# Performance work log

Hardware: AMD Instinct MI355X
Metric: run time of the kernel (lower is better)

## Reference

```python
"""One layer of a hybrid bidirectional encoder trunk (parallel head groups, Hymba-style),
applied with the same weights to two request groups.

Inputs:  x_prompt (BATCH, SEQ, D_MODEL), x_sample (DEC_BATCH, DEC_SEQ, D_MODEL),
         mem_prompt (BATCH, MEM_TOKENS, D_MODEL), mem_sample (DEC_BATCH, MEM_TOKENS, D_MODEL),
         plus layer weights stacked over DEPTH.
Outputs: (y_prompt (BATCH, SEQ, D_MODEL), y_sample (DEC_BATCH, DEC_SEQ, D_MODEL)).

Per layer:
  h = x + W_out [ NA(q_a,k_a,v_a) || DiffAttn(rope(q_b), rope(k_b), v_b) ],  [q_a..v_b] = RMSNorm(x) W_in
  h = h + MemCrossAttn(RMSNorm(h), RMSNorm(mem))
  h = h + SwiGLU(RMSNorm(h))
followed by one final RMSNorm.
"""
import math
import jax, jax.numpy as jnp
from jax import lax
import numpy as np

D_MODEL = 2048
BATCH = 2
SEQ = 16384
DEPTH = 1
DEC_BATCH = 4
DEC_SEQ = 4096

GRID_W = 64
NA_HEADS = 8
NA_HD = 128
NA_WIN_ROWS = 8
NA_WIN_COLS = 16
DIFF_HEADS = 8
DIFF_DK = 64
DIFF_DV = 2 * DIFF_DK
Q_BLOCK = 128
ROPE_THETA = 10000.0
MEM_TOKENS = 256
MEM_HEADS = 4
MEM_HD = D_MODEL // MEM_HEADS
D_FF = ((8 * D_MODEL // 3 + 255) // 256) * 256
NA_W = NA_HEADS * NA_HD
DIFF_QK_W = DIFF_HEADS * 2 * DIFF_DK
DIFF_V_W = DIFF_HEADS * DIFF_DV
MIX_W = NA_W + DIFF_V_W
IN_W = 3 * NA_W + 2 * DIFF_QK_W + DIFF_V_W
RMS_EPS = 1e-6
SUBLN_EPS = 1e-5


def rms_norm(x, g, eps=RMS_EPS):
    xf = x.astype(jnp.float32)
    y = xf * lax.rsqrt(jnp.mean(xf * xf, axis=-1, keepdims=True) + eps)
    return (y * g.astype(jnp.float32)).astype(x.dtype)


def rotary_tables(T):
    inv = 1.0 / (ROPE_THETA ** (jnp.arange(0, DIFF_DK, 2, dtype=jnp.float32) / DIFF_DK))
    ang = jnp.arange(T, dtype=jnp.float32)[:, None] * inv[None, :]
    ang = jnp.concatenate([ang, ang], axis=-1)
    return jnp.cos(ang), jnp.sin(ang)


def apply_rope(x, cos, sin):
    c = cos[None, :, None, None, :]
    s = sin[None, :, None, None, :]
    xf = x.astype(jnp.float32)
    x1, x2 = jnp.split(xf, 2, axis=-1)
    rot = jnp.concatenate([-x2, x1], axis=-1)
    return (xf * c + rot * s).astype(x.dtype)


def neighbourhood_attention(q, k, v, rpb):
    """2-D neighbourhood attention. q,k,v: (B, T, NA_HEADS, NA_HD); rpb: (NA_HEADS, 2*NA_WIN_ROWS-1, 2*NA_WIN_COLS-1)."""
    B, T = q.shape[0], q.shape[1]
    rows = T // GRID_W
    wr = min(NA_WIN_ROWS, rows)
    q4 = q.reshape(B, rows, GRID_W, NA_HEADS, NA_HD)
    k4 = k.reshape(B, rows, GRID_W, NA_HEADS, NA_HD)
    v4 = v.reshape(B, rows, GRID_W, NA_HEADS, NA_HD)
    col_start = np.clip(np.arange(GRID_W) - NA_WIN_COLS // 2, 0, GRID_W - NA_WIN_COLS)
    col_idx = col_start[:, None] + np.arange(NA_WIN_COLS)[None, :]
    dc_idx = col_idx - np.arange(GRID_W)[:, None] + (NA_WIN_COLS - 1)
    scale = NA_HD ** -0.5

    def row_block(r):
        rs = jnp.clip(r - wr // 2, 0, rows - wr)
        q_r = lax.dynamic_index_in_dim(q4, r, axis=1, keepdims=False)
        k_rows = lax.dynamic_slice_in_dim(k4, rs, wr, axis=1)
        v_rows = lax.dynamic_slice_in_dim(v4, rs, wr, axis=1)
        k_win = k_rows[:, :, col_idx]
        v_win = v_rows[:, :, col_idx]
        dr_idx = rs + jnp.arange(wr) - r + (NA_WIN_ROWS - 1)
        bias = rpb[:, dr_idx[None, :, None], dc_idx[:, None, :]]
        s = jnp.einsum('bchd,bicjhd->bhcij', q_r, k_win).astype(jnp.float32) * scale
        s = s + bias.astype(jnp.float32)[None]
        p = jax.nn.softmax(s.reshape(B, NA_HEADS, GRID_W, wr * NA_WIN_COLS), axis=-1)
        p = p.reshape(B, NA_HEADS, GRID_W, wr, NA_WIN_COLS).astype(v.dtype)
        return jnp.einsum('bhcij,bicjhd->bchd', p, v_win)

    out = lax.map(row_block, jnp.arange(rows, dtype=jnp.int32))
    return out.transpose(1, 0, 2, 3, 4).reshape(B, T, NA_W)


def differential_attention(q, k, v, lam, g_subln, lam_init):
    """q,k: (B, T, H, 2, DIFF_DK) (already rotated); v: (B, T, H, DIFF_DV)."""
    B, T = q.shape[0], q.shape[1]
    nblk = T // Q_BLOCK
    scale = DIFF_DK ** -0.5
    qb = q.reshape(B, nblk, Q_BLOCK, DIFF_HEADS, 2, DIFF_DK).transpose(1, 0, 2, 3, 4, 5)

    def q_block(qi):
        s = jnp.einsum('bqhsd,bkhsd->bhsqk', qi, k).astype(jnp.float32) * scale
        p = jax.nn.softmax(s, axis=-1)
        a = (p[:, :, 0] - lam * p[:, :, 1]).astype(v.dtype)
        return jnp.einsum('bhqk,bkhd->bqhd', a, v)

    o = lax.map(q_block, qb).transpose(1, 0, 2, 3, 4).reshape(B, T, DIFF_HEADS, DIFF_DV)
    o = rms_norm(o, g_subln, eps=SUBLN_EPS) * (1.0 - lam_init)
    return o.reshape(B, T, DIFF_V_W)


def memory_cross_attention(h, mem, g_x, g_mem, w_mq, w_mkv, w_mo):
    B, T = h.shape[0], h.shape[1]
    M = mem.shape[1]
    hn = rms_norm(h, g_x)
    mn = rms_norm(mem, g_mem)
    q = (hn @ w_mq).reshape(B, T, MEM_HEADS, MEM_HD)
    kv = mn @ w_mkv
    k = kv[..., :D_MODEL].reshape(B, M, MEM_HEADS, MEM_HD)
    v = kv[..., D_MODEL:].reshape(B, M, MEM_HEADS, MEM_HD)
    s = jnp.einsum('bqhd,bkhd->bhqk', q, k).astype(jnp.float32) * (MEM_HD ** -0.5)
    p = jax.nn.softmax(s, axis=-1).astype(v.dtype)
    o = jnp.einsum('bhqk,bkhd->bqhd', p, v).reshape(B, T, D_MODEL)
    return o @ w_mo


def swiglu_ffn(h, g_ffn, w_gate_up, w_down):
    hn = rms_norm(h, g_ffn)
    gu = hn @ w_gate_up
    gate, up = gu[..., :D_FF], gu[..., D_FF:]
    return (jax.nn.silu(gate) * up) @ w_down


def encoder_trunk(x, mem, g_mix, w_in, rpb, lam_q1, lam_k1, lam_q2, lam_k2, g_subln, w_out,
                  g_xattn, g_mem, w_mq, w_mkv, w_mo, g_ffn, w_gate_up, w_down, g_final):
    B, T = x.shape[0], x.shape[1]
    cos, sin = rotary_tables(T)
    splits = [NA_W, 2 * NA_W, 3 * NA_W, 3 * NA_W + DIFF_QK_W, 3 * NA_W + 2 * DIFF_QK_W]
    for l in range(DEPTH):
        lam_init = 0.8 - 0.6 * math.exp(-0.3 * l)
        xn = rms_norm(x, g_mix[l])
        proj = xn @ w_in[l]
        na_q, na_k, na_v, df_q, df_k, df_v = jnp.split(proj, splits, axis=-1)
        na_o = neighbourhood_attention(
            na_q.reshape(B, T, NA_HEADS, NA_HD),
            na_k.reshape(B, T, NA_HEADS, NA_HD),
            na_v.reshape(B, T, NA_HEADS, NA_HD), rpb[l])
        df_q = apply_rope(df_q.reshape(B, T, DIFF_HEADS, 2, DIFF_DK), cos, sin)
        df_k = apply_rope(df_k.reshape(B, T, DIFF_HEADS, 2, DIFF_DK), cos, sin)
        lam = (jnp.exp(jnp.sum(lam_q1[l].astype(jnp.float32) * lam_k1[l].astype(jnp.float32)))
               - jnp.exp(jnp.sum(lam_q2[l].astype(jnp.float32) * lam_k2[l].astype(jnp.float32)))
               + lam_init)
        df_o = differential_attention(df_q, df_k, df_v.reshape(B, T, DIFF_HEADS, DIFF_DV),
                                      lam, g_subln[l], lam_init)
        x = x + jnp.concatenate([na_o, df_o], axis=-1) @ w_out[l]
        x = x + memory_cross_attention(x, mem, g_xattn[l], g_mem[l], w_mq[l], w_mkv[l], w_mo[l])
        x = x + swiglu_ffn(x, g_ffn[l], w_gate_up[l], w_down[l])
    return rms_norm(x, g_final)


def setup_inputs(seed: int = 0) -> dict:
    key = jax.random.key(seed)
    ks = jax.random.split(key, 24)
    f32 = jnp.float32

    def w(k, shape, fan_in):
        return jax.random.normal(k, shape, f32) * (fan_in ** -0.5)

    def gain(k, shape):
        return 1.0 + 0.01 * jax.random.normal(k, shape, f32)

    return {
        "x_prompt": jax.random.normal(ks[0], (BATCH, SEQ, D_MODEL), f32),
        "x_sample": jax.random.normal(ks[1], (DEC_BATCH, DEC_SEQ, D_MODEL), f32),
        "mem_prompt": jax.random.normal(ks[2], (BATCH, MEM_TOKENS, D_MODEL), f32),
        "mem_sample": jax.random.normal(ks[3], (DEC_BATCH, MEM_TOKENS, D_MODEL), f32),
        "g_mix": gain(ks[4], (DEPTH, D_MODEL)),
        "w_in": w(ks[5], (DEPTH, D_MODEL, IN_W), D_MODEL),
        "rpb": 0.1 * jax.random.normal(ks[6], (DEPTH, NA_HEADS, 2 * NA_WIN_ROWS - 1, 2 * NA_WIN_COLS - 1), f32),
        "lam_q1": 0.1 * jax.random.normal(ks[7], (DEPTH, DIFF_DK), f32),
        "lam_k1": 0.1 * jax.random.normal(ks[8], (DEPTH, DIFF_DK), f32),
        "lam_q2": 0.1 * jax.random.normal(ks[9], (DEPTH, DIFF_DK), f32),
        "lam_k2": 0.1 * jax.random.normal(ks[10], (DEPTH, DIFF_DK), f32),
        "g_subln": gain(ks[11], (DEPTH, DIFF_DV)),
        "w_out": w(ks[12], (DEPTH, MIX_W, D_MODEL), MIX_W),
        "g_xattn": gain(ks[13], (DEPTH, D_MODEL)),
        "g_mem": gain(ks[14], (DEPTH, D_MODEL)),
        "w_mq": w(ks[15], (DEPTH, D_MODEL, D_MODEL), D_MODEL),
        "w_mkv": w(ks[16], (DEPTH, D_MODEL, 2 * D_MODEL), D_MODEL),
        "w_mo": w(ks[17], (DEPTH, D_MODEL, D_MODEL), D_MODEL),
        "g_ffn": gain(ks[18], (DEPTH, D_MODEL)),
        "w_gate_up": w(ks[19], (DEPTH, D_MODEL, 2 * D_FF), D_MODEL),
        "w_down": w(ks[20], (DEPTH, D_FF, D_MODEL), D_FF),
        "g_final": gain(ks[21], (D_MODEL,)),
    }


def reference(x_prompt, x_sample, mem_prompt, mem_sample, g_mix, w_in, rpb, lam_q1, lam_k1,
              lam_q2, lam_k2, g_subln, w_out, g_xattn, g_mem, w_mq, w_mkv, w_mo, g_ffn,
              w_gate_up, w_down, g_final):
    y_prompt = encoder_trunk(x_prompt, mem_prompt, g_mix, w_in, rpb, lam_q1, lam_k1, lam_q2, lam_k2,
                             g_subln, w_out, g_xattn, g_mem, w_mq, w_mkv, w_mo, g_ffn,
                             w_gate_up, w_down, g_final)
    y_sample = encoder_trunk(x_sample, mem_sample, g_mix, w_in, rpb, lam_q1, lam_k1, lam_q2, lam_k2,
                             g_subln, w_out, g_xattn, g_mem, w_mq, w_mkv, w_mo, g_ffn,
                             w_gate_up, w_down, g_final)
    return (y_prompt, y_sample)
```

## Files before the change

kernel.hip:

```cpp
#include <hip/hip_runtime.h>
#include <hip/hip_cooperative_groups.h>
#include <cstdio>
#include <cstdint>
namespace cg = cooperative_groups;

#ifndef MK_MULTI
#define MK_MULTI 0
#endif

#define LAS __attribute__((address_space(3)))
typedef unsigned short bf16_t;
typedef short bf16x8 __attribute__((ext_vector_type(8)));
typedef short s16x4 __attribute__((ext_vector_type(4)));
typedef float f32x2 __attribute__((ext_vector_type(2)));
typedef float f32x4 __attribute__((ext_vector_type(4)));
typedef float f32x16 __attribute__((ext_vector_type(16)));
typedef unsigned u32x2 __attribute__((ext_vector_type(2)));
typedef unsigned u32x4 __attribute__((ext_vector_type(4)));

constexpr int DM = 2048, TP = 16384, TS = 4096, NP = 2 * TP, NS = 4 * TS, MT = NP + NS;
constexpr int INW = 6144, DFF = 5632, NGU = 2 * DFF, MEMT = 256, NMEM = 6 * MEMT, NSW = 1024;
constexpr float RMS_EPS = 1e-6f, SUBLN_EPS = 1e-5f, LOG2E = 1.4426950408889634f;
constexpr float NA_QS = 0.08838834764831845f * LOG2E, DF_QS = 0.125f * LOG2E, MEM_QS = 0.04419417382415922f * LOG2E;
constexpr float LAM_INIT = 0.2f;
// ... 248 lines not shown
    __device__ __forceinline__ void operator()(AccRef acc, const Unit& u, int wr, int wc, int fr, int fq) const {
        const int zz = u.z % 24, b = zz >> 2, h = zz & 3; bf16_t* base; int ldc; float sc;
        if (u.z < 24) { base = wqk + ((size_t)(b * 1024 + h * 256)) * DM + u.pn * BM; ldc = DM; sc = MEM_QS; }
        else { base = wvo + ((size_t)(b * 2048 + u.pm * BM)) * NSW + h * 256; ldc = NSW; sc = 1.0f; }
        base += wc * 32 + 8 * fq;
#pragma unroll
        for (int ai = 0; ai < 2; ++ai)
#pragma unroll
            for (int m = 0; m < 4; ++m) { bf16_t* rowp = base + (size_t)(wr * 64 + fr + ai * HALF + m * 16) * ldc;
#pragma unroll
                for (int bj = 0; bj < 2; ++bj) { const f32x4 v0 = acc[ai][bj][m][0] * sc, v1 = acc[ai][bj][m][1] * sc; u32x4 w;
                    w.x = cvt_pk_bf16(v0[0], v0[1]); w.y = cvt_pk_bf16(v0[2], v0[3]); w.z = cvt_pk_bf16(v1[0], v1[1]); w.w = cvt_pk_bf16(v1[2], v1[3]);
                    *(u32x4*)(rowp + bj * HALF) = w; } }
    }
};
__device__ __forceinline__ float row_rs4(const float* ss, int row, int fq) {
    const f32x4* p = (const f32x4*)(ss + (size_t)row * 32 + fq * 8); const f32x4 a = p[0], b = p[1];
    float s = ((a[0] + a[1]) + (a[2] + a[3])) + ((b[0] + b[1]) + (b[2] + b[3]));
    s += __shfl_xor(s, 16); s += __shfl_xor(s, 32);
    return __builtin_amdgcn_rsqf(s * (1.0f / DM) + RMS_EPS);
}
struct EpiResid {
    static constexpr bool PERM = false;
    const float* basef; const bf16_t* baseb; bf16_t* ob; int ldo; float* ss;
    __device__ __forceinline__ void operator()(AccRef acc, const Unit& u, int wr, int wc, int fr, int fq) const {
        const int col0 = u.pn * BM + wc * 32 + 4 * fq;
#pragma unroll
        for (int ai = 0; ai < 2; ++ai)
#pragma unroll
            for (int m = 0; m < 4; ++m) { const int row = u.pm * BM + ai * HALF + wr * 64 + m * 16 + fr; const size_t off = (size_t)row * DM + col0; bf16_t* orow = ob + (size_t)row * ldo + col0; float q = 0.f;
#pragma unroll
                for (int bj = 0; bj < 2; ++bj)
#pragma unroll
                    for (int n = 0; n < 2; ++n) { const int o2 = bj * HALF + n * 16; f32x4 bv;
                        if (baseb) { const u32x2 w = *(const u32x2*)(baseb + off + o2); bv = (f32x4){__uint_as_float(w.x << 16), __uint_as_float(w.x & 0xffff0000u), __uint_as_float(w.y << 16), __uint_as_float(w.y & 0xffff0000u)}; }
                        else bv = *(const f32x4*)(basef + off + o2);
                        const f32x4 o = bv + acc[ai][bj][m][n]; q += (o[0] * o[0] + o[1] * o[1]) + (o[2] * o[2] + o[3] * o[3]);
                        u32x2 w2; w2.x = cvt_pk_bf16(o[0], o[1]); w2.y = cvt_pk_bf16(o[2], o[3]); *(u32x2*)(orow + o2) = w2; }
                q += __shfl_xor(q, 16); q += __shfl_xor(q, 32);
                if (fq == 0) ss[(size_t)row * 32 + u.pn * 4 + wc] = q; }
    }
};
struct EpiX { static constexpr bool PERM = false; const float* xp; const float* xs; bf16_t* ob; float* ss;
    __device__ __forceinline__ void operator()(AccRef acc, const Unit& u, int wr, int wc, int fr, int fq) const {
        const float* base = (u.pm < NP / 256) ? xp : xs - (size_t)NP * DM; EpiResid E{base, nullptr, ob, DM, ss}; E(acc, u, wr, wc, fr, fq); } };
struct EpiS {
    static constexpr bool PERM = false;
    float* S; const float* ss;
    __device__ __forceinline__ void operator()(AccRef acc, const Unit& u, int wr, int wc, int fr, int fq) const {
        const int col0 = u.pn * BM + wc * 32 + 4 * fq;
#pragma unroll
        for (int ai = 0; ai < 2; ++ai)
#pragma unroll
            for (int m = 0; m < 4; ++m) { const int row = u.pm * BM + ai * HALF + wr * 64 + m * 16 + fr; const float rr = row_rs4(ss, row, fq); float* rowp = S + (size_t)row * NSW + col0;
#pragma unroll
                for (int bj = 0; bj < 2; ++bj)
#pragma unroll
                    for (int n = 0; n < 2; ++n) *(f32x4*)(rowp + bj * HALF + n * 16) = acc[ai][bj][m][n] * rr; }
    }
};
struct EpiGU {
    static constexpr bool PERM = true;
    bf16_t* act; const float* ss;
    __device__ __forceinline__ void operator()(AccRef acc, const Unit& u, int wr, int wc, int fr, int fq) const {
        bf16_t* base = act + u.pn * HALF + wc * 32 + 8 * fq;
#pragma unroll
        for (int ai = 0; ai < 2; ++ai)
#pragma unroll
            for (int m = 0; m < 4; ++m) { const int row = u.pm * BM + ai * HALF + wr * 64 + m * 16 + fr; const float rr = row_rs4(ss, row, fq); float o[8];
#pragma unroll
                for (int n = 0; n < 2; ++n)
#pragma unroll
                    for (int e = 0; e < 4; ++e) { const float g = acc[ai][0][m][n][e] * rr, up = acc[ai][1][m][n][e] * rr;
                        o[n * 4 + e] = g * __builtin_amdgcn_rcpf(1.0f + __builtin_amdgcn_exp2f(-g * LOG2E)) * up; }
                u32x4 w; w.x = cvt_pk_bf16(o[0], o[1]); w.y = cvt_pk_bf16(o[2], o[3]); w.z = cvt_pk_bf16(o[4], o[5]); w.w = cvt_pk_bf16(o[6], o[7]);
                *(u32x4*)(base + (size_t)row * DFF) = w; }
    }
};
}

namespace att {
#define SBAR() __builtin_amdgcn_sched_barrier(0)
constexpr float THR = 8.0f;
constexpr int SHM_V = 16384, SHM_K = 16384, OFF_K = 2 * SHM_V, OFF_WS = OFF_K + 2 * SHM_K, OFF_RPB = OFF_WS + 8 * 256, OFF_STG = OFF_RPB + 2048, OFF_END = OFF_STG + 8 * 8192;
constexpr int DF_R = 5, DF_D = 4;
constexpr int DF_K = DF_R * SHM_V, DF_KSZ = 8192, DF_WS = DF_K + DF_R * DF_KSZ, DF_STG = 0  , DF_END = DF_WS + 8 * 256;
static_assert(8 * 8192 <= DF_K, "output stage fits inside the V ring");
static_assert(DF_END <= 147456 && OFF_END <= 147456, "attention LDS maps fit the dynamic LDS allocation");
__device__ __forceinline__ int crow(int r, int hi) { return (r & 3) + 8 * (r >> 2) + 4 * hi; }
#define KSWZ128(row, colB) ((row) * 256 + ((colB) ^ (((row) & 7) << 4)))
#define KSWZ64(row, colB) ((row) * 128 + ((colB) ^ ((((row) >> 1) & 7) << 4)))
__device__ __forceinline__ int v_st(int k, int c) { const int kk = (k & ~0xC) | ((k & 4) << 1) | ((k & 8) >> 1); return ((kk >> 3) * 4 + (c >> 5)) * 512 + ((kk & 7) * 32 + (c & 31)) * 2; }
__device__ __forceinline__ int v_rd_base(int lane) { return ((lane & 3) << 3) | (((lane >> 2) & 3) << 6) | (((lane >> 4) & 1) << 5) | (((lane >> 5) & 1) << 8); }
constexpr int v_rd_off(int d0, int ks, int half) { return d0 * 512 + ks * 4096 + half * 2048; }
template <int OFF> __device__ __forceinline__ s16x4 tr_read(int vb) { s16x4 r; asm volatile("ds_read_b64_tr_b16 %0, %1 offset:%2" : "=&v"(r) : "v"(vb), "i"(OFF) : "memory"); return r; }
template <int D0> __device__ __forceinline__ void pv_one(f32x16& od, int vb, bf16x8 pa0, bf16x8 pa1, bf16x8 pa2, bf16x8 pa3) {
    const s16x4 l0 = tr_read<v_rd_off(D0, 0, 0)>(vb), h0 = tr_read<v_rd_off(D0, 0, 1)>(vb), l1 = tr_read<v_rd_off(D0, 1, 0)>(vb), h1 = tr_read<v_rd_off(D0, 1, 1)>(vb);
    const s16x4 l2 = tr_read<v_rd_off(D0, 2, 0)>(vb), h2 = tr_read<v_rd_off(D0, 2, 1)>(vb), l3 = tr_read<v_rd_off(D0, 3, 0)>(vb), h3 = tr_read<v_rd_off(D0, 3, 1)>(vb);
    asm volatile("s_waitcnt lgkmcnt(0)" ::: "memory"); SBAR();
#define PK(L, H) (bf16x8){L[0], L[1], L[2], L[3], H[0], H[1], H[2], H[3]}
    od = __builtin_amdgcn_mfma_f32_32x32x16_bf16(pa0, PK(l0, h0), od, 0, 0, 0);
    od = __builtin_amdgcn_mfma_f32_32x32x16_bf16(pa1, PK(l1, h1), od, 0, 0, 0);
    od = __builtin_amdgcn_mfma_f32_32x32x16_bf16(pa2, PK(l2, h2), od, 0, 0, 0);
    od = __builtin_amdgcn_mfma_f32_32x32x16_bf16(pa3, PK(l3, h3), od, 0, 0, 0);
#undef PK
}
template <int D0> __device__ __forceinline__ void pv_rd(s16x4 (&L)[4], s16x4 (&H)[4], int vb) {
    L[0] = tr_read<v_rd_off(D0, 0, 0)>(vb); H[0] = tr_read<v_rd_off(D0, 0, 1)>(vb); L[1] = tr_read<v_rd_off(D0, 1, 0)>(vb); H[1] = tr_read<v_rd_off(D0, 1, 1)>(vb);
    L[2] = tr_read<v_rd_off(D0, 2, 0)>(vb); H[2] = tr_read<v_rd_off(D0, 2, 1)>(vb); L[3] = tr_read<v_rd_off(D0, 3, 0)>(vb); H[3] = tr_read<v_rd_off(D0, 3, 1)>(vb);
}
#define PV_PK(L, H) (bf16x8){L[0], L[1], L[2], L[3], H[0], H[1], H[2], H[3]}
#define PV_MMA(od, L, H) do { od = __builtin_amdgcn_mfma_f32_32x32x16_bf16(pa0, PV_PK(L[0], H[0]), od, 0, 0, 0); od = __builtin_amdgcn_mfma_f32_32x32x16_bf16(pa1, PV_PK(L[1], H[1]), od, 0, 0, 0); \
    od = __builtin_amdgcn_mfma_f32_32x32x16_bf16(pa2, PV_PK(L[2], H[2]), od, 0, 0, 0); od = __builtin_amdgcn_mfma_f32_32x32x16_bf16(pa3, PV_PK(L[3], H[3]), od, 0, 0, 0); } while (0)
__device__ __forceinline__ void pv_all_pre(f32x16* o, int vb, bf16x8 pa0, bf16x8 pa1, bf16x8 pa2, bf16x8 pa3) {
    s16x4 L0[4], H0[4], L1[4], H1[4], L2[4], H2[4], L3[4], H3[4];
    pv_rd<0>(L0, H0, vb); pv_rd<1>(L1, H1, vb);
    asm volatile("s_waitcnt lgkmcnt(8)" ::: "memory"); SBAR(); PV_MMA(o[0], L0, H0); SBAR();
    pv_rd<2>(L2, H2, vb);
    asm volatile("s_waitcnt lgkmcnt(8)" ::: "memory"); SBAR(); PV_MMA(o[1], L1, H1); SBAR();
    pv_rd<3>(L3, H3, vb);
    asm volatile("s_waitcnt lgkmcnt(8)" ::: "memory"); SBAR(); PV_MMA(o[2], L2, H2); SBAR();
    asm volatile("s_waitcnt lgkmcnt(0)" ::: "memory"); SBAR(); PV_MMA(o[3], L3, H3); SBAR();
}
__device__ __forceinline__ void pv_all(f32x16* o, int vb, bf16x8 pa0, bf16x8 pa1, bf16x8 pa2, bf16x8 pa3) {
    pv_one<0>(o[0], vb, pa0, pa1, pa2, pa3); pv_one<1>(o[1], vb, pa0, pa1, pa2, pa3); pv_one<2>(o[2], vb, pa0, pa1, pa2, pa3); pv_one<3>(o[3], vb, pa0, pa1, pa2, pa3);
}
__device__ __forceinline__ void softmax_tile(f32x16& p0, f32x16& p1, float& m_reg, float& l_reg, float& alpha, bf16x8& pa0, bf16x8& pa1, bf16x8& pa2, bf16x8& pa3) {
    float pmax = p0[0];
#pragma unroll
    for (int r = 1; r < 16; ++r) pmax = fmaxf(pmax, p0[r]);
#pragma unroll
    for (int r = 0; r < 16; ++r) pmax = fmaxf(pmax, p1[r]);
    { auto rr = __builtin_amdgcn_permlane32_swap(__float_as_uint(pmax), __float_as_uint(pmax), false, false); pmax = fmaxf(__uint_as_float(rr[0]), __uint_as_float(rr[1])); }
    float mn;
    if (__builtin_expect(__all(pmax - m_reg <= THR), 1)) { mn = m_reg; alpha = 1.f; }
    else { mn = fmaxf(m_reg, pmax); alpha = __builtin_amdgcn_exp2f(m_reg - mn); m_reg = mn; }
#pragma unroll
    for (int r = 0; r < 16; ++r) { p0[r] = __builtin_amdgcn_exp2f(p0[r] - mn); p1[r] = __builtin_amdgcn_exp2f(p1[r] - mn); }
    float ps = 0.f;
#pragma unroll
    for (int r = 0; r < 16; ++r) ps += p0[r];
#pragma unroll
    for (int r = 0; r < 16; ++r) ps += p1[r];
    { auto rr = __builtin_amdgcn_permlane32_swap(__float_as_uint(ps), __float_as_uint(ps), false, false); ps = __uint_as_float(rr[0]) + __uint_as_float(rr[1]); }
    l_reg = l_reg * alpha + ps;
#define PK4(P, BASE, OUT) do { unsigned a0 = cvt_pk_bf16(P[BASE + 0], P[BASE + 1]), a1 = cvt_pk_bf16(P[BASE + 2], P[BASE + 3]);   \
    unsigned b0 = cvt_pk_bf16(P[BASE + 4], P[BASE + 5]), b1 = cvt_pk_bf16(P[BASE + 6], P[BASE + 7]);                              \
    auto r0 = __builtin_amdgcn_permlane32_swap(a0, b0, false, false); auto r1 = __builtin_amdgcn_permlane32_swap(a1, b1, false, false); \
    u32x4 w = {r0[0], r1[0], r0[1], r1[1]}; OUT = __builtin_bit_cast(bf16x8, w); } while (0)
    PK4(p0, 0, pa0); PK4(p0, 8, pa1); PK4(p1, 0, pa2); PK4(p1, 8, pa3);
#undef PK4
}
__device__ __forceinline__ void softmax_rel(f32x16& p0, f32x16& p1, float& m_reg, float& l_reg, f32x16& negm, float& alpha, bool first, bf16x8& pa0, bf16x8& pa1, bf16x8& pa2, bf16x8& pa3) {
    float pmax = p0[0];
#pragma unroll
    for (int r = 1; r < 16; ++r) pmax = fmaxf(pmax, p0[r]);
#pragma unroll
    for (int r = 0; r < 16; ++r) pmax = fmaxf(pmax, p1[r]);
    { auto rr = __builtin_amdgcn_permlane32_swap(__float_as_uint(pmax), __float_as_uint(pmax), false, false); pmax = fmaxf(__uint_as_float(rr[0]), __uint_as_float(rr[1])); }
    alpha = 1.f;
    if (__builtin_expect(first || !__all(pmax <= THR), 0)) {
        const float dl = first ? pmax : fmaxf(pmax, 0.f);
        m_reg += dl; alpha = first ? 1.f : __builtin_amdgcn_exp2f(-dl);
#pragma unroll
        for (int r = 0; r < 16; ++r) { p0[r] -= dl; p1[r] -= dl; negm[r] = -m_reg; }
    }
#pragma unroll
    for (int r = 0; r < 16; ++r) { p0[r] = __builtin_amdgcn_exp2f(p0[r]); p1[r] = __builtin_amdgcn_exp2f(p1[r]); }
    float ps0 = 0.f, ps1 = 0.f;
#pragma unroll
    for (int r = 0; r < 16; ++r) { ps0 += p0[r]; ps1 += p1[r]; }
    float ps = ps0 + ps1;
    { auto rr = __builtin_amdgcn_permlane32_swap(__float_as_uint(ps), __float_as_uint(ps), false, false); ps = __uint_as_float(rr[0]) + __uint_as_float(rr[1]); }
    l_reg = l_reg * alpha + ps;
#define PK4(P, BASE, OUT) do { unsigned a0 = cvt_pk_bf16(P[BASE + 0], P[BASE + 1]), a1 = cvt_pk_bf16(P[BASE + 2], P[BASE + 3]);   \
    unsigned b0 = cvt_pk_bf16(P[BASE + 4], P[BASE + 5]), b1 = cvt_pk_bf16(P[BASE + 6], P[BASE + 7]);                              \
    auto r0 = __builtin_amdgcn_permlane32_swap(a0, b0, false, false); auto r1 = __builtin_amdgcn_permlane32_swap(a1, b1, false, false); \
    u32x4 w = {r0[0], r1[0], r0[1], r1[1]}; OUT = __builtin_bit_cast(bf16x8, w); } while (0)
    PK4(p0, 0, pa0); PK4(p0, 8, pa1); PK4(p1, 0, pa2); PK4(p1, 8, pa3);
#undef PK4
}
#define ATT_RESC2(a) do { if (__any((a) < 1.f)) { if (hi == 0) al_l[r32] = (a); asm volatile("s_waitcnt lgkmcnt(0)" ::: "memory"); \
    _Pragma("unroll") for (int r = 0; r < 16; ++r) { const float f_ = al_l[crow(r, hi)]; o[0][r] *= f_; o[1][r] *= f_; o[2][r] *= f_; o[3][r] *= f_; } } } while (0)
#define ATT_RESC(a) do { if (__any((a) < 1.f)) { if (hi == 0) al_l[r32] = (a); asm volatile("s_waitcnt lgkmcnt(0)" ::: "memory"); \
    _Pragma("unroll") for (int d = 0; d < 4; ++d) _Pragma("unroll") for (int r = 0; r < 16; ++r) o[d][r] *= al_l[crow(r, hi)]; } } while (0)

__device__ __forceinline__ void diff_unit(const bf16_t* __restrict__ proj, bf16_t* __restrict__ mix, float* __restrict__ o1s, const float* __restrict__ g_sub, float lam,
                                          int rowbase, int T, int h, int qb, char* lds, int widk) {
    const int tid = tid_l(widk), wid = tid >> 6, lane = tid & 63, r32 = lane & 31, hi = lane >> 5;
    char* V_lds = lds; char* K_lds = lds + DF_K;
    float* wsf = (float*)(lds + DF_WS) + wid * 64; float* li_l = wsf; float* al_l = wsf + 32;
    LAS unsigned char* ldsl = (LAS unsigned char*)lds; const int widu = __builtin_amdgcn_readfirstlane(wid);
    unsigned kgo, vgo[2];
    { const int X = wid * 1024 + lane * 16, krow = X >> 7, kcolB = (X & 127) ^ (((krow >> 1) & 7) << 4); kgo = (unsigned)(krow * INW * 2 + kcolB); }
#pragma unroll
    for (int i = 0; i < 2; ++i) { const int X = wid * 1024 + lane * 16 + i * 8192, sub = X >> 9, e = (X & 511) >> 1, kk = (sub >> 2) * 8 + (e >> 5), cc = (sub & 3) * 32 + (e & 31);
        const int k = (kk & ~0xC) | ((kk & 4) << 1) | ((kk & 8) >> 1); vgo[i] = (unsigned)((k * INW + cc) * 2); }
    const int vb0 = (int)(uintptr_t)V_lds + v_rd_base(lane);
    const int NT = T / 64; const int q0 = qb * 256;
    const bf16_t* Vh = proj + (size_t)rowbase * INW + 5120 + h * 128;
#define BAR() do { asm volatile("" ::: "memory"); __builtin_amdgcn_s_barrier(); asm volatile("" ::: "memory"); } while (0)
#pragma unroll 1
    for (int s = 0; s < 2; ++s) {
        const bf16_t* Kh = proj + (size_t)rowbase * INW + 4096 + h * 128 + s * 64;
        const unsigned qoff = ((unsigned)(rowbase + q0 + wid * 32 + r32) * INW + 3072 + h * 128 + s * 64 + hi * 8) * 2u;
        bf16x8 qr[4];
#pragma unroll
        for (int d0 = 0; d0 < 4; ++d0) qr[d0] = *(const bf16x8*)((const char*)proj + qoff + d0 * 32);
        float m_reg = 0.f, l_reg = 0.f; f32x16 o[4], negm = f32x16{};
#pragma unroll
        for (int d = 0; d < 4; ++d) o[d] = f32x16{};
#define DDMA(j, b) do { const char* kt = (const char*)Kh + (size_t)(j) * (64 * INW * 2); const char* vt = (const char*)Vh + (size_t)(j) * (64 * INW * 2); \
        __builtin_amdgcn_global_load_lds((const unsigned*)(kt + kgo), (LAS unsigned*)(ldsl + DF_K + (b) * DF_KSZ + widu * 1024), 16, 0, 0); \
        __builtin_amdgcn_global_load_lds((const unsigned*)(vt + vgo[0]), (LAS unsigned*)(ldsl + (b) * SHM_V + widu * 1024), 16, 0, 0); \
        __builtin_amdgcn_global_load_lds((const unsigned*)(vt + vgo[1]), (LAS unsigned*)(ldsl + (b) * SHM_V + widu * 1024 + 8192), 16, 0, 0); } while (0)
#pragma unroll
        for (int t = 0; t < DF_D; ++t) DDMA(t, t);
        asm volatile("s_waitcnt vmcnt(%0)" :: "n"(3 * (DF_D - 1)) : "memory"); BAR();
        bf16x8 kf[8];
#define KLOAD(slot) do { const char* Ks_ = K_lds + (slot) * DF_KSZ; _Pragma("unroll") for (int d0 = 0; d0 < 4; ++d0) { const int cb = (d0 * 16 + hi * 8) * 2; \
            kf[2 * d0] = *(const bf16x8*)(Ks_ + KSWZ64(r32, cb)); kf[2 * d0 + 1] = *(const bf16x8*)(Ks_ + KSWZ64(32 + r32, cb)); } } while (0)
        int bsl = 0;
#pragma unroll 1
        for (int j = 0; j < NT; ++j) {
            f32x16 p0, p1;
            KLOAD(bsl);
            p0 = __builtin_amdgcn_mfma_f32_32x32x16_bf16(kf[0], qr[0], negm, 0, 0, 0); p1 = __builtin_amdgcn_mfma_f32_32x32x16_bf16(kf[1], qr[0], negm, 0, 0, 0);
#pragma unroll
            for (int d0 = 1; d0 < 4; ++d0) { p0 = __builtin_amdgcn_mfma_f32_32x32x16_bf16(kf[2 * d0], qr[d0], p0, 0, 0, 0); p1 = __builtin_amdgcn_mfma_f32_32x32x16_bf16(kf[2 * d0 + 1], qr[d0], p1, 0, 0, 0); }
            float alpha; bf16x8 pa0, pa1, pa2, pa3;
            softmax_rel(p0, p1, m_reg, l_reg, negm, alpha, j == 0, pa0, pa1, pa2, pa3);
            ATT_RESC2(alpha);
            if (j + DF_D <= NT) asm volatile("s_waitcnt vmcnt(%0) lgkmcnt(0)" :: "n"(3 * (DF_D - 2)) : "memory"); else asm volatile("s_waitcnt vmcnt(0) lgkmcnt(0)" ::: "memory");
            BAR();
            if (j + DF_D < NT) { const int b2 = bsl >= 1 ? bsl - 1 : DF_R - 1; DDMA(j + DF_D, b2); }
            const int bn = bsl == DF_R - 1 ? 0 : bsl + 1;
            pv_all_pre(o, vb0 + bsl * SHM_V, pa0, pa1, pa2, pa3);
            bsl = bn;
        }
#undef KLOAD
        asm volatile("s_waitcnt lgkmcnt(0)" ::: "memory");
        BAR();
#undef DDMA
        if (hi == 0) li_l[r32] = l_reg;
        asm volatile("s_waitcnt lgkmcnt(0)" ::: "memory");
        float rli[16];
#pragma unroll
        for (int r = 0; r < 16; ++r) rli[r] = __builtin_amdgcn_rcpf(li_l[crow(r, hi)]);
        f32x4* o1v = (f32x4*)((char*)o1s + (unsigned)tid * 256u);
        if (s == 0) {
#pragma unroll
            for (int d = 0; d < 4; ++d)
#pragma unroll
                for (int r = 0; r < 16; r += 4) o1v[d * 4 + (r >> 2)] = (f32x4){o[d][r] * rli[r], o[d][r + 1] * rli[r + 1], o[d][r + 2] * rli[r + 2], o[d][r + 3] * rli[r + 3]};
        } else {
#pragma unroll
            for (int d = 0; d < 4; ++d)
#pragma unroll
                for (int r = 0; r < 16; r += 4) { const f32x4 t = o1v[d * 4 + (r >> 2)];
#pragma unroll
                    for (int e = 0; e < 4; ++e) o[d][r + e] = t[e] - lam * (o[d][r + e] * rli[r + e]); }
            float gs[4];
#pragma unroll
            for (int d = 0; d < 4; ++d) gs[d] = g_sub[d * 32 + r32] * (1.0f - LAM_INIT);
            bf16_t* stg = (bf16_t*)(lds + DF_STG) + wid * 4096;
#pragma unroll
            for (int r = 0; r < 16; ++r) {
                float q = (o[0][r] * o[0][r] + o[1][r] * o[1][r]) + (o[2][r] * o[2][r] + o[3][r] * o[3][r]);
                q += __shfl_xor(q, 1); q += __shfl_xor(q, 2); q += __shfl_xor(q, 4); q += __shfl_xor(q, 8); q += __shfl_xor(q, 16);
                const float rn = __builtin_amdgcn_rsqf(q * (1.0f / 128.0f) + SUBLN_EPS);
#pragma unroll
                for (int d = 0; d < 4; ++d) stg[crow(r, hi) * 128 + d * 32 + r32] = (bf16_t)f2bf(o[d][r] * rn * gs[d]);
            }
            asm volatile("s_waitcnt lgkmcnt(0)" ::: "memory");
            const unsigned goff = ((unsigned)(rowbase + q0 + wid * 32 + (lane >> 4)) * DM + 1024 + h * 128 + (lane & 15) * 8) * 2u;
#pragma unroll
            for (int i = 0; i < 8; ++i) { const u32x4 v = *(const u32x4*)(stg + (i * 4 + (lane >> 4)) * 128 + (lane & 15) * 8); *(u32x4*)((char*)mix + goff + (unsigned)(i * 4 * DM * 2)) = v; }
            asm volatile("s_waitcnt lgkmcnt(0)" ::: "memory"); BAR();
        }
    }
#undef BAR
}

__device__ __forceinline__ void na_unit(const bf16_t* __restrict__ proj, bf16_t* __restrict__ mix, const float* __restrict__ rpb,
                                        int rowbase, int ROWS, int h, int rg, char* lds, int widk) {
    const int tid = tid_l(widk), wid = tid >> 6, lane = tid & 63, r32 = lane & 31, hi = lane >> 5;
    char* V_lds = lds; char* K_lds = lds + OFF_K;
    float* wsf = (float*)(lds + OFF_WS) + wid * 64; float* li_l = wsf; float* al_l = wsf + 32;
    float* rpbL = (float*)(lds + OFF_RPB);
    LAS unsigned char* ldsl = (LAS unsigned char*)lds; const int widu = __builtin_amdgcn_readfirstlane(wid);
    unsigned kgo[2], vgo[2];
#pragma unroll
    for (int i = 0; i < 2; ++i) { const int X = wid * 1024 + lane * 16 + i * 8192;
        { const int krow = X >> 8, kcolB = (X & 255) ^ ((krow & 7) << 4); kgo[i] = (unsigned)(krow * INW * 2 + kcolB); }
        { const int sub = X >> 9, e = (X & 511) >> 1, kk = (sub >> 2) * 8 + (e >> 5), cc = (sub & 3) * 32 + (e & 31); const int k = (kk & ~0xC) | ((kk & 4) << 1) | ((kk & 8) >> 1); vgo[i] = (unsigned)((k * INW + cc) * 2); } }
    const int vb0 = (int)(uintptr_t)V_lds + v_rd_base(lane);
    const int r0 = rg * 4, rq = r0 + (wid >> 1), c = 32 * (wid & 1) + r32;
    const int rsw = min(max(rq - 4, 0), ROWS - 8), cs = min(max(c - 8, 0), 48);
    const int klo = min(max(r0 - 4, 0), ROWS - 8), khi = min(max(r0 + 3 - 4, 0), ROWS - 8) + 8;
    for (int i = tid; i < 465; i += NTHREADS) rpbL[i] = rpb[h * 465 + i] * LOG2E;
    const bf16_t* Kh = proj + (size_t)rowbase * INW + 1024 + h * 128;
    const bf16_t* Vh = proj + (size_t)rowbase * INW + 2048 + h * 128;
    const bf16_t* Qw = proj + (size_t)(rowbase + rq * 64 + c) * INW + h * 128 + hi * 8;
    bf16x8 qr[8];
#pragma unroll
    for (int d0 = 0; d0 < 8; ++d0) qr[d0] = *(const bf16x8*)(Qw + d0 * 16);
    float m_reg = -1e30f, l_reg = 0.f; f32x16 o[4];
#pragma unroll
    for (int d = 0; d < 4; ++d) o[d] = f32x16{};
#define NDMA(kr, b) do { const char* kt = (const char*)Kh + (size_t)(kr) * (64 * INW * 2); const char* vt = (const char*)Vh + (size_t)(kr) * (64 * INW * 2); \
        __builtin_amdgcn_global_load_lds((const unsigned*)(kt + kgo[0]), (LAS unsigned*)(ldsl + OFF_K + (b) * SHM_K + widu * 1024), 16, 0, 0); \
        __builtin_amdgcn_global_load_lds((const unsigned*)(kt + kgo[1]), (LAS unsigned*)(ldsl + OFF_K + (b) * SHM_K + widu * 1024 + 8192), 16, 0, 0); \
        __builtin_amdgcn_global_load_lds((const unsigned*)(vt + vgo[0]), (LAS unsigned*)(ldsl + (b) * SHM_V + widu * 1024), 16, 0, 0); \
        __builtin_amdgcn_global_load_lds((const unsigned*)(vt + vgo[1]), (LAS unsigned*)(ldsl + (b) * SHM_V + widu * 1024 + 8192), 16, 0, 0); } while (0)
    NDMA(klo, 0); asm volatile("s_waitcnt vmcnt(0)" ::: "memory"); __syncthreads();
#pragma unroll 1
    for (int kr = klo; kr < khi; ++kr) {
        const int b = (kr - klo) & 1;
        if (kr + 1 < khi) NDMA(kr + 1, b ^ 1);
        if (kr >= rsw && kr < rsw + 8) {
            f32x16 p0 = f32x16{}, p1 = f32x16{};
            const char* Ks = K_lds + b * SHM_K;
#pragma unroll
            for (int d0 = 0; d0 < 8; ++d0) { const int cb = (d0 * 16 + hi * 8) * 2;
                const bf16x8 b0 = *(const bf16x8*)(Ks + KSWZ128(r32, cb)); const bf16x8 b1 = *(const bf16x8*)(Ks + KSWZ128(32 + r32, cb));
                p0 = __builtin_amdgcn_mfma_f32_32x32x16_bf16(b0, qr[d0], p0, 0, 0, 0); p1 = __builtin_amdgcn_mfma_f32_32x32x16_bf16(b1, qr[d0], p1, 0, 0, 0); }
            const float* brow = rpbL + (kr - rq + 7) * 31;
#pragma unroll
            for (int r = 0; r < 16; ++r) {
                const int kc = crow(r, hi), kc2 = kc + 32;
                const int i0 = min(max(kc - c + 15, 0), 30), i1 = min(max(kc2 - c + 15, 0), 30);
                const float b0 = brow[i0], b1 = brow[i1];
                p0[r] = ((unsigned)(kc - cs) < 16u) ? p0[r] + b0 : -1e30f;
                p1[r] = ((unsigned)(kc2 - cs) < 16u) ? p1[r] + b1 : -1e30f;
            }
            float alpha; bf16x8 pa0, pa1, pa2, pa3;
            softmax_tile(p0, p1, m_reg, l_reg, alpha, pa0, pa1, pa2, pa3);
            ATT_RESC(alpha);
            pv_all(o, vb0 + b * SHM_V, pa0, pa1, pa2, pa3);
        }
        asm volatile("s_waitcnt vmcnt(0)" ::: "memory");
        __syncthreads();
    }
#undef NDMA
    if (hi == 0) li_l[r32] = l_reg;
    asm volatile("s_waitcnt lgkmcnt(0)" ::: "memory");
    bf16_t* stg = (bf16_t*)(lds + OFF_STG) + wid * 4096;
#pragma unroll
    for (int r = 0; r < 16; ++r) { const float rl = __builtin_amdgcn_rcpf(li_l[crow(r, hi)]);
#pragma unroll
        for (int d = 0; d < 4; ++d) stg[crow(r, hi) * 128 + d * 32 + r32] = (bf16_t)f2bf(o[d][r] * rl); }
    asm volatile("s_waitcnt lgkmcnt(0)" ::: "memory");
    bf16_t* gp = mix + (size_t)(rowbase + rq * 64 + 32 * (wid & 1) + (lane >> 4)) * DM + h * 128 + (lane & 15) * 8;
#pragma unroll
    for (int i = 0; i < 8; ++i) { const u32x4 v = *(const u32x4*)(stg + (i * 4 + (lane >> 4)) * 128 + (lane & 15) * 8); *(u32x4*)gp = v; gp += 4 * DM; }
    __syncthreads();
}
#undef SBAR
}

template <int MODE> __device__ __forceinline__ int dest_row(int n) {
    if (MODE == 1) { if (n < 3072 || n >= 5120) return n; const int d = n & 63, blk = n & ~63, nn = d >> 5, dd = d & 31; return blk + 32 * (dd >> 4) + 8 * ((dd >> 2) & 3) + 4 * nn + (dd & 3); }
    if (MODE == 2) { if (n < DFF) return 256 * (n >> 7) + (n & 127); const int n2 = n - DFF; return 256 * (n2 >> 7) + 128 + (n2 & 127); }
    return n;
}
template <int MODE> __device__ __forceinline__ void p0_transpose_item(const float* __restrict__ W, int K, int N, bf16_t* __restrict__ WT, const float* __restrict__ gain, LAS float* scr, int item, int lane) {
    const int nblk = N / 32, kb = item / nblk, nb = item % nblk, k0 = 64 * kb, n0 = 32 * nb;
#pragma unroll 8
    for (int i = 0; i < 32; ++i) { const int kk = 2 * i + (lane >> 5); const float g = gain ? gain[k0 + kk] : 1.0f; scr[kk * 33 + (lane & 31)] = W[(size_t)(k0 + kk) * N + n0 + (lane & 31)] * g; }
    asm volatile("s_waitcnt lgkmcnt(0)" ::: "memory");
    const int c = lane & 7;
#pragma unroll
    for (int j = 0; j < 4; ++j) { const int n = (lane >> 3) + 8 * j; const LAS float* s = scr + (8 * c) * 33 + n;
        u32x4 o; o.x = pk2(s[0 * 33], s[1 * 33]); o.y = pk2(s[2 * 33], s[3 * 33]); o.z = pk2(s[4 * 33], s[5 * 33]); o.w = pk2(s[6 * 33], s[7 * 33]);
        *(u32x4*)(WT + (size_t)dest_row<MODE>(n0 + n) * K + k0 + 8 * c) = o; }
    asm volatile("s_waitcnt lgkmcnt(0)" ::: "memory");
}
__device__ __forceinline__ float row_ssq(const float* xrow, int lane, f32x4 (&v)[8]) {
    const f32x4* xr = (const f32x4*)xrow + lane; float s = 0.f;
#pragma unroll
    for (int j = 0; j < 8; ++j) { v[j] = xr[64 * j]; s += (v[j][0] * v[j][0] + v[j][1] * v[j][1]) + (v[j][2] * v[j][2] + v[j][3] * v[j][3]); }
    return wave_sum(s);
}
__device__ __forceinline__ void sincos_d(double x, double& sn, double& cs) {
    const double k = __builtin_rint(x * 0.6366197723675814); const double r0 = __builtin_fma(-k, 1.5707963267948966, x); const double r = __builtin_fma(-k, 6.123233995736766e-17, r0);
    const double r2 = r * r;
    double s = -1.0 / 1307674368000.0; s = s * r2 + 1.0 / 6227020800.0; s = s * r2 - 1.0 / 39916800.0; s = s * r2 + 1.0 / 362880.0; s = s * r2 - 1.0 / 5040.0; s = s * r2 + 1.0 / 120.0; s = s * r2 - 1.0 / 6.0; s = s * r2 * r + r;
    double c = 1.0 / 20922789888000.0; c = c * r2 - 1.0 / 87178291200.0; c = c * r2 + 1.0 / 479001600.0; c = c * r2 - 1.0 / 3628800.0; c = c * r2 + 1.0 / 40320.0; c = c * r2 - 1.0 / 720.0; c = c * r2 + 1.0 / 24.0; c = c * r2 - 0.5; c = c * r2 + 1.0;
    const int q = ((int)k) & 3;
    sn = (q == 0) ? s : (q == 1) ? c : (q == 2) ? -s : -c;
    cs = (q == 0) ? c : (q == 1) ? -s : (q == 2) ? -c : s;
}

struct Args { const float* in[22]; float* out; unsigned char* ws; int ph_lo, ph_hi; };
constexpr int NPHASE = 10;

// ... 277 lines not shown
```

Measured before the change: 10.26 ms.

## Pipeline K fragment LDS reads with MFMAs and defer softmax cross-lane reductions in diff attention

```diff
diff --git a/kernel.hip b/kernel.hip
--- a/kernel.hip
+++ b/kernel.hip
@@ -424,12 +424,13 @@
 #undef PK4
 }
 __device__ __forceinline__ void softmax_rel(f32x16& p0, f32x16& p1, float& m_reg, float& l_reg, f32x16& negm, float& alpha, bool first, bf16x8& pa0, bf16x8& pa1, bf16x8& pa2, bf16x8& pa3) {
-    float pmax = p0[0];
-#pragma unroll
-    for (int r = 1; r < 16; ++r) pmax = fmaxf(pmax, p0[r]);
-#pragma unroll
-    for (int r = 0; r < 16; ++r) pmax = fmaxf(pmax, p1[r]);
-    { auto rr = __builtin_amdgcn_permlane32_swap(__float_as_uint(pmax), __float_as_uint(pmax), false, false); pmax = fmaxf(__uint_as_float(rr[0]), __uint_as_float(rr[1])); }
+    float ma = __builtin_fmaxf(__builtin_fmaxf(p0[0], p0[1]), p0[2]), mb = __builtin_fmaxf(__builtin_fmaxf(p0[8], p0[9]), p0[10]);
+    float mc = __builtin_fmaxf(__builtin_fmaxf(p1[0], p1[1]), p1[2]), md = __builtin_fmaxf(__builtin_fmaxf(p1[8], p1[9]), p1[10]);
+    ma = __builtin_fmaxf(__builtin_fmaxf(ma, p0[3]), p0[4]); mb = __builtin_fmaxf(__builtin_fmaxf(mb, p0[11]), p0[12]); mc = __builtin_fmaxf(__builtin_fmaxf(mc, p1[3]), p1[4]); md = __builtin_fmaxf(__builtin_fmaxf(md, p1[11]), p1[12]);
+    ma = __builtin_fmaxf(__builtin_fmaxf(ma, p0[5]), p0[6]); mb = __builtin_fmaxf(__builtin_fmaxf(mb, p0[13]), p0[14]); mc = __builtin_fmaxf(__builtin_fmaxf(mc, p1[5]), p1[6]); md = __builtin_fmaxf(__builtin_fmaxf(md, p1[13]), p1[14]);
+    ma = __builtin_fmaxf(__builtin_fmaxf(ma, p0[7]), mb); mc = __builtin_fmaxf(__builtin_fmaxf(mc, p1[7]), md);
+    float pmax = __builtin_fmaxf(__builtin_fmaxf(ma, p0[15]), __builtin_fmaxf(mc, p1[15]));
+    { auto rr = __builtin_amdgcn_permlane32_swap(__float_as_uint(pmax), __float_as_uint(pmax), false, false); pmax = __builtin_fmaxf(__uint_as_float(rr[0]), __uint_as_float(rr[1])); }
     alpha = 1.f;
     if (__builtin_expect(first || !__all(pmax <= THR), 0)) {
         const float dl = first ? pmax : fmaxf(pmax, 0.f);
@@ -439,18 +440,14 @@
     }
 #pragma unroll
     for (int r = 0; r < 16; ++r) { p0[r] = __builtin_amdgcn_exp2f(p0[r]); p1[r] = __builtin_amdgcn_exp2f(p1[r]); }
-    float ps0 = 0.f, ps1 = 0.f;
-#pragma unroll
-    for (int r = 0; r < 16; ++r) { ps0 += p0[r]; ps1 += p1[r]; }
-    float ps = ps0 + ps1;
-    { auto rr = __builtin_amdgcn_permlane32_swap(__float_as_uint(ps), __float_as_uint(ps), false, false); ps = __uint_as_float(rr[0]) + __uint_as_float(rr[1]); }
-    l_reg = l_reg * alpha + ps;
-#define PK4(P, BASE, OUT) do { unsigned a0 = cvt_pk_bf16(P[BASE + 0], P[BASE + 1]), a1 = cvt_pk_bf16(P[BASE + 2], P[BASE + 3]);   \
-    unsigned b0 = cvt_pk_bf16(P[BASE + 4], P[BASE + 5]), b1 = cvt_pk_bf16(P[BASE + 6], P[BASE + 7]);                              \
-    auto r0 = __builtin_amdgcn_permlane32_swap(a0, b0, false, false); auto r1 = __builtin_amdgcn_permlane32_swap(a1, b1, false, false); \
-    u32x4 w = {r0[0], r1[0], r0[1], r1[1]}; OUT = __builtin_bit_cast(bf16x8, w); } while (0)
-    PK4(p0, 0, pa0); PK4(p0, 8, pa1); PK4(p1, 0, pa2); PK4(p1, 8, pa3);
-#undef PK4
+    float ps0 = p0[0], ps1 = p1[0], ps2 = p0[8], ps3 = p1[8];
+#pragma unroll
+    for (int r = 1; r < 8; ++r) { ps0 += p0[r]; ps1 += p1[r]; ps2 += p0[8 + r]; ps3 += p1[8 + r]; }
+    l_reg = l_reg * alpha + ((ps0 + ps1) + (ps2 + ps3));
+#define PK4N(P, BASE, OUT) do { u32x4 w = {cvt_pk_bf16(P[BASE + 0], P[BASE + 1]), cvt_pk_bf16(P[BASE + 2], P[BASE + 3]), cvt_pk_bf16(P[BASE + 4], P[BASE + 5]), cvt_pk_bf16(P[BASE + 6], P[BASE + 7])}; \
+    OUT = __builtin_bit_cast(bf16x8, w); } while (0)
+    PK4N(p0, 0, pa0); PK4N(p0, 8, pa1); PK4N(p1, 0, pa2); PK4N(p1, 8, pa3);
+#undef PK4N
 }
 #define ATT_RESC2(a) do { if (__any((a) < 1.f)) { if (hi == 0) al_l[r32] = (a); asm volatile("s_waitcnt lgkmcnt(0)" ::: "memory"); \
     _Pragma("unroll") for (int r = 0; r < 16; ++r) { const float f_ = al_l[crow(r, hi)]; o[0][r] *= f_; o[1][r] *= f_; o[2][r] *= f_; o[3][r] *= f_; } } } while (0)
@@ -467,7 +464,7 @@
     { const int X = wid * 1024 + lane * 16, krow = X >> 7, kcolB = (X & 127) ^ (((krow >> 1) & 7) << 4); kgo = (unsigned)(krow * INW * 2 + kcolB); }
 #pragma unroll
     for (int i = 0; i < 2; ++i) { const int X = wid * 1024 + lane * 16 + i * 8192, sub = X >> 9, e = (X & 511) >> 1, kk = (sub >> 2) * 8 + (e >> 5), cc = (sub & 3) * 32 + (e & 31);
-        const int k = (kk & ~0xC) | ((kk & 4) << 1) | ((kk & 8) >> 1); vgo[i] = (unsigned)((k * INW + cc) * 2); }
+        vgo[i] = (unsigned)((kk * INW + cc) * 2); }
     const int vb0 = (int)(uintptr_t)V_lds + v_rd_base(lane);
     const int NT = T / 64; const int q0 = qb * 256;
     const bf16_t* Vh = proj + (size_t)rowbase * INW + 5120 + h * 128;
@@ -489,17 +486,24 @@
 #pragma unroll
         for (int t = 0; t < DF_D; ++t) DDMA(t, t);
         asm volatile("s_waitcnt vmcnt(%0)" :: "n"(3 * (DF_D - 1)) : "memory"); BAR();
-        bf16x8 kf[8];
-#define KLOAD(slot) do { const char* Ks_ = K_lds + (slot) * DF_KSZ; _Pragma("unroll") for (int d0 = 0; d0 < 4; ++d0) { const int cb = (d0 * 16 + hi * 8) * 2; \
-            kf[2 * d0] = *(const bf16x8*)(Ks_ + KSWZ64(r32, cb)); kf[2 * d0 + 1] = *(const bf16x8*)(Ks_ + KSWZ64(32 + r32, cb)); } } while (0)
+        int ka[4];
+#pragma unroll
+        for (int d0 = 0; d0 < 4; ++d0) ka[d0] = (int)(uintptr_t)K_lds + KSWZ64(r32, (d0 * 16 + hi * 8) * 2);
+#define KRD(dst, addr, OFF) asm volatile("ds_read_b128 %0, %1 offset:" #OFF : "=&v"(dst) : "v"(addr) : "memory")
         int bsl = 0;
 #pragma unroll 1
         for (int j = 0; j < NT; ++j) {
             f32x16 p0, p1;
-            KLOAD(bsl);
-            p0 = __builtin_amdgcn_mfma_f32_32x32x16_bf16(kf[0], qr[0], negm, 0, 0, 0); p1 = __builtin_amdgcn_mfma_f32_32x32x16_bf16(kf[1], qr[0], negm, 0, 0, 0);
-#pragma unroll
-            for (int d0 = 1; d0 < 4; ++d0) { p0 = __builtin_amdgcn_mfma_f32_32x32x16_bf16(kf[2 * d0], qr[d0], p0, 0, 0, 0); p1 = __builtin_amdgcn_mfma_f32_32x32x16_bf16(kf[2 * d0 + 1], qr[d0], p1, 0, 0, 0); }
+            { const int kb = bsl * DF_KSZ; bf16x8 k0, k1, k2, k3, k4, k5, k6, k7; const int a0 = ka[0] + kb, a1 = ka[1] + kb, a2 = ka[2] + kb, a3 = ka[3] + kb;
+              KRD(k0, a0, 0); KRD(k1, a0, 4096); KRD(k2, a1, 0); KRD(k3, a1, 4096); KRD(k4, a2, 0); KRD(k5, a2, 4096); KRD(k6, a3, 0); KRD(k7, a3, 4096);
+              asm volatile("s_waitcnt lgkmcnt(6)" ::: "memory"); SBAR();
+              p0 = __builtin_amdgcn_mfma_f32_32x32x16_bf16(k0, qr[0], negm, 0, 0, 0); p1 = __builtin_amdgcn_mfma_f32_32x32x16_bf16(k1, qr[0], negm, 0, 0, 0); SBAR();
+              asm volatile("s_waitcnt lgkmcnt(4)" ::: "memory"); SBAR();
+              p0 = __builtin_amdgcn_mfma_f32_32x32x16_bf16(k2, qr[1], p0, 0, 0, 0); p1 = __builtin_amdgcn_mfma_f32_32x32x16_bf16(k3, qr[1], p1, 0, 0, 0); SBAR();
+              asm volatile("s_waitcnt lgkmcnt(2)" ::: "memory"); SBAR();
+              p0 = __builtin_amdgcn_mfma_f32_32x32x16_bf16(k4, qr[2], p0, 0, 0, 0); p1 = __builtin_amdgcn_mfma_f32_32x32x16_bf16(k5, qr[2], p1, 0, 0, 0); SBAR();
+              asm volatile("s_waitcnt lgkmcnt(0)" ::: "memory"); SBAR();
+              p0 = __builtin_amdgcn_mfma_f32_32x32x16_bf16(k6, qr[3], p0, 0, 0, 0); p1 = __builtin_amdgcn_mfma_f32_32x32x16_bf16(k7, qr[3], p1, 0, 0, 0); SBAR(); }
             float alpha; bf16x8 pa0, pa1, pa2, pa3;
             softmax_rel(p0, p1, m_reg, l_reg, negm, alpha, j == 0, pa0, pa1, pa2, pa3);
             ATT_RESC2(alpha);
@@ -507,13 +511,14 @@
             BAR();
             if (j + DF_D < NT) { const int b2 = bsl >= 1 ? bsl - 1 : DF_R - 1; DDMA(j + DF_D, b2); }
             const int bn = bsl == DF_R - 1 ? 0 : bsl + 1;
-            pv_all_pre(o, vb0 + bsl * SHM_V, pa0, pa1, pa2, pa3);
+            __builtin_amdgcn_s_setprio(1); pv_all_pre(o, vb0 + bsl * SHM_V, pa0, pa1, pa2, pa3); __builtin_amdgcn_s_setprio(0);
             bsl = bn;
         }
-#undef KLOAD
+#undef KRD
         asm volatile("s_waitcnt lgkmcnt(0)" ::: "memory");
         BAR();
 #undef DDMA
+        { auto rr = __builtin_amdgcn_permlane32_swap(__float_as_uint(l_reg), __float_as_uint(l_reg), false, false); l_reg = __uint_as_float(rr[0]) + __uint_as_float(rr[1]); }
         if (hi == 0) li_l[r32] = l_reg;
         asm volatile("s_waitcnt lgkmcnt(0)" ::: "memory");
         float rli[16];
```

Measured after the change: 10.14 ms. No clear change (-1.2%).
